# Performance work log

Measured on AMD Instinct MI355X. Metric: run time of the kernel, lower is better.

## Reference

```python
"""Hybrid bidirectional encoder trunk: interleaved S5 / RG-LRU token mixers, PEER product-key expert channel mixer,
DeepNorm post-LayerNorm, Gemma-3n style gated per-layer input embeddings.

Inputs:
  x_prompt (BATCH, SEQ, D_MODEL), x_sample (DEC_BATCH, DEC_SEQ, D_MODEL)
  p_prompt (DEPTH, BATCH, SEQ, PLE_DIM), p_sample (DEPTH, DEC_BATCH, DEC_SEQ, PLE_DIM)
  shared weights (see setup_inputs)
Outputs: (y_prompt (BATCH, SEQ, D_MODEL), y_sample (DEC_BATCH, DEC_SEQ, D_MODEL))
"""
import math
import jax, jax.numpy as jnp
from jax import lax

D_MODEL = 1024
BATCH = 8
SEQ = 4096
DEPTH = 2
DEC_BATCH = 16
DEC_SEQ = 2048

PLE_DIM = 256
N_MIXERS = 2
N_S5_LAYERS = (DEPTH + 1) // 2
N_RG_LAYERS = DEPTH // 2
S5_WIDTH = D_MODEL
S5_GROUP = 16
S5_GROUPS = S5_WIDTH // S5_GROUP
S5_STATE = 64
S5_DT_MIN = 1e-3
S5_DT_MAX = 1e-1
RG_WIDTH = D_MODEL
RG_BLOCKS = 4
RG_BLOCK = RG_WIDTH // RG_BLOCKS
RG_CONV = 4
RG_CONV_LEFT = 1
RG_C = 8.0
PEER_HEADS = 8
PEER_NKEYS = 128
PEER_EXPERTS = PEER_NKEYS * PEER_NKEYS
PEER_QDIM = 256
PEER_HALF = PEER_QDIM // 2
PEER_TOPK = 16
PEER_CHUNK = 512
ALPHA = (2 * DEPTH) ** 0.25
BETA = (8 * DEPTH) ** -0.25
LN_EPS = 1e-5


F32 = jnp.float32


def _layernorm(x, g, b):
    xf = x.astype(F32)
    mu = jnp.mean(xf, axis=-1, keepdims=True)
    var = jnp.mean(jnp.square(xf - mu), axis=-1, keepdims=True)
    return ((xf - mu) * lax.rsqrt(var + LN_EPS) * g.astype(F32) + b.astype(F32)).astype(x.dtype)


def _cplx_combine(left, right):
    a1r, a1i, b1r, b1i = left
    a2r, a2i, b2r, b2i = right
    return (a1r * a2r - a1i * a2i,
            a1r * a2i + a1i * a2r,
            a2r * b1r - a2i * b1i + b2r,
            a2r * b1i + a2i * b1r + b2i)


def _real_combine(left, right):
    a1, b1 = left
    a2, b2 = right
    return (a1 * a2, a2 * b1 + b2)


def _s5_direction(ug, lam_re, lam_im, log_step, b_re, b_im, c_re, c_im, reverse):
    L = ug.shape[1]
    step = jnp.exp(log_step.astype(F32))[:, None]
    lr = lam_re.astype(F32)
    li = lam_im.astype(F32)
    mag = jnp.exp(lr * step)
    ang = li * step
    ar = mag * jnp.cos(ang)
    ai = mag * jnp.sin(ang)
    den = lr * lr + li * li
    zr = ar - 1.0
    qr = (zr * lr + ai * li) / den
    qi = (ai * lr - zr * li) / den
    br = b_re.astype(F32)
    bi = b_im.astype(F32)
    bbr = qr[..., None] * br - qi[..., None] * bi
    bbi = qr[..., None] * bi + qi[..., None] * br
    bu_r = jnp.einsum('blgc,gpc->blgp', ug, bbr)
    bu_i = jnp.einsum('blgc,gpc->blgp', ug, bbi)
    a_r = jnp.broadcast_to(ar, (1, L) + ar.shape)
    a_i = jnp.broadcast_to(ai, (1, L) + ai.shape)
    _, _, h_r, h_i = lax.associative_scan(_cplx_combine, (a_r, a_i, bu_r, bu_i), reverse=reverse, axis=1)
    return (jnp.einsum('blgp,gcp->blgc', h_r, c_re.astype(F32))
            - jnp.einsum('blgp,gcp->blgc', h_i, c_im.astype(F32)))


def _s5_mixer(x, w_in, lam_re, lam_im, log_step, b_re, b_im, c_re, c_im, d_skip, w_glu):
    bsz, L, _ = x.shape
    u = (x @ w_in).astype(F32)
    ug = u.reshape(bsz, L, S5_GROUPS, S5_GROUP)
    y = (_s5_direction(ug, lam_re[0], lam_im[0], log_step[0], b_re[0], b_im[0], c_re[0], c_im[0], False)
         + _s5_direction(ug, lam_re[1], lam_im[1], log_step[1], b_re[1], b_im[1], c_re[1], c_im[1], True))
    y = y.reshape(bsz, L, S5_WIDTH) + d_skip.astype(F32) * u
    h = jax.nn.gelu(y).astype(x.dtype)
    val, gate = jnp.split(h @ w_glu, 2, axis=-1)
    return val * jax.nn.sigmoid(gate)


def _rg_direction(cf, cb, w_a, b_a, w_x, b_x, lam, reverse):
    shape = cf.shape
    r_gate = jax.nn.sigmoid(jnp.einsum('blhi,hij->blhj', cb, w_a.astype(F32)).reshape(shape) + b_a.astype(F32))
    i_gate = jax.nn.sigmoid(jnp.einsum('blhi,hij->blhj', cb, w_x.astype(F32)).reshape(shape) + b_x.astype(F32))
    log_a = -RG_C * r_gate * jax.nn.softplus(-lam.astype(F32))
    a = jnp.exp(log_a)
    b = jnp.sqrt(-jnp.expm1(2.0 * log_a)) * (i_gate * cf)
    _, h = lax.associative_scan(_real_combine, (a, b), reverse=reverse, axis=1)
    return h


def _rg_mixer(x, w_in, conv_w, conv_b, w_ga, b_ga, w_gx, b_gx, lam, w_out):
    bsz, L, _ = x.shape
    g, r = jnp.split(x @ w_in, 2, axis=-1)
    rp = jnp.pad(r, ((0, 0), (RG_CONV_LEFT, RG_CONV - 1 - RG_CONV_LEFT), (0, 0)))
    c = conv_b + sum(rp[:, k:k + L] * conv_w[k] for k in range(RG_CONV))
    cf = c.astype(F32)
    cb = cf.reshape(bsz, L, RG_BLOCKS, RG_BLOCK)
    h = (_rg_direction(cf, cb, w_ga[0], b_ga[0], w_gx[0], b_gx[0], lam[0], False)
         + _rg_direction(cf, cb, w_ga[1], b_ga[1], w_gx[1], b_gx[1], lam[1], True))
    y = h.astype(x.dtype) * jax.nn.gelu(g)
    return y @ w_out


def _peer(x, w_q, subkeys, u_tab, v_tab):
    bsz, L, D = x.shape
    T = bsz * L
    xt = x.reshape(T, D)
    q = (xt @ w_q).astype(F32).reshape(T, PEER_HEADS, 2, PEER_HALF)
    s = jnp.einsum('thcd,cnd->thcn', q, subkeys.astype(F32))
    sv, si = lax.top_k(s, PEER_TOPK)
    cand_s = (sv[:, :, 0, :, None] + sv[:, :, 1, None, :]).reshape(T, PEER_HEADS, PEER_TOPK * PEER_TOPK)
    cand_e = (si[:, :, 0, :, None] * PEER_NKEYS + si[:, :, 1, None, :]).reshape(T, PEER_HEADS, PEER_TOPK * PEER_TOPK)
    top_s, top_p = lax.top_k(cand_s, PEER_TOPK)
    experts = jnp.take_along_axis(cand_e, top_p, axis=-1).reshape(T, PEER_HEADS * PEER_TOPK)
    gates = jax.nn.softmax(top_s, axis=-1).reshape(T, PEER_HEADS * PEER_TOPK)
    chunk = math.gcd(T, PEER_CHUNK)
    n_blocks = T // chunk

    def expert_block(args):
        xc, ec, gc = args
        act = jax.nn.gelu(jnp.einsum('ckd,cd->ck', u_tab[ec], xc).astype(F32))
        return jnp.einsum('ck,ckd->cd', (gc * act).astype(xc.dtype), v_tab[ec])

    out = lax.map(expert_block, (xt.reshape(n_blocks, chunk, D),
                                 experts.reshape(n_blocks, chunk, PEER_HEADS * PEER_TOPK),
                                 gates.reshape(n_blocks, chunk, PEER_HEADS * PEER_TOPK)))
    return out.reshape(bsz, L, D)


def _trunk(x, p, s5, rg, ln, peer, ple):
    ln1_g, ln1_b, ln2_g, ln2_b = ln
    peer_w_q, peer_subkeys, peer_u, peer_v = peer
    ple_w_proj, ple_w_gate = ple
    for i in range(DEPTH):
        j = i // N_MIXERS
        if i % N_MIXERS == 0:
            mix = _s5_mixer(x, *(w[j] for w in s5))
        else:
            mix = _rg_mixer(x, *(w[j] for w in rg))
        x = _layernorm(ALPHA * x + mix, ln1_g[i], ln1_b[i])
        x = _layernorm(ALPHA * x + _peer(x, peer_w_q[i], peer_subkeys[i], peer_u[i], peer_v[i]), ln2_g[i], ln2_b[i])
        x = x + (p[i] @ ple_w_proj[i]) * jax.nn.sigmoid(x @ ple_w_gate[i])
    return x


def setup_inputs(seed: int = 0) -> dict:
    key = jax.random.key(seed)
    ks = jax.random.split(key, 40)

    def nrm(k, shape, scale):
        return jax.random.normal(k, shape, F32) * scale

    NA, NB, D = N_S5_LAYERS, N_RG_LAYERS, D_MODEL
    G, P, GC = S5_GROUPS, S5_STATE, S5_GROUP
    lam_im_base = math.pi * jnp.arange(P, dtype=F32)
    u_rg = jax.random.uniform(ks[10], (NB, 2, RG_WIDTH), F32, 0.9, 0.999)
    a_rg = u_rg ** (1.0 / RG_C)
    inputs = {
        'x_prompt': nrm(ks[0], (BATCH, SEQ, D), 1.0),
        'x_sample': nrm(ks[1], (DEC_BATCH, DEC_SEQ, D), 1.0),
        'p_prompt': nrm(ks[2], (DEPTH, BATCH, SEQ, PLE_DIM), 1.0),
        'p_sample': nrm(ks[3], (DEPTH, DEC_BATCH, DEC_SEQ, PLE_DIM), 1.0),
        's5_w_in': nrm(ks[4], (NA, D, S5_WIDTH), D ** -0.5),
        's5_lam_re': -0.5 + nrm(ks[5], (NA, 2, G, P), 0.01),
        's5_lam_im': lam_im_base + nrm(ks[6], (NA, 2, G, P), 0.01),
        's5_log_step': jax.random.uniform(ks[7], (NA, 2, G), F32, math.log(S5_DT_MIN), math.log(S5_DT_MAX)),
        's5_b_re': nrm(ks[8], (NA, 2, G, P, GC), (2 * GC) ** -0.5),
        's5_b_im': nrm(ks[9], (NA, 2, G, P, GC), (2 * GC) ** -0.5),
        's5_c_re': nrm(ks[11], (NA, 2, G, GC, P), (2 * P) ** -0.5),
        's5_c_im': nrm(ks[12], (NA, 2, G, GC, P), (2 * P) ** -0.5),
        's5_d': nrm(ks[13], (NA, S5_WIDTH), 1.0),
        's5_w_glu': jnp.concatenate([nrm(ks[14], (NA, S5_WIDTH, D), BETA * S5_WIDTH ** -0.5),
                                     nrm(ks[15], (NA, S5_WIDTH, D), S5_WIDTH ** -0.5)], axis=-1),
        'rg_w_in': nrm(ks[16], (NB, D, 2 * RG_WIDTH), D ** -0.5),
        'rg_conv_w': nrm(ks[17], (NB, RG_CONV, RG_WIDTH), RG_CONV ** -0.5),
        'rg_conv_b': nrm(ks[18], (NB, RG_WIDTH), 0.01),
        'rg_w_gate_a': nrm(ks[19], (NB, 2, RG_BLOCKS, RG_BLOCK, RG_BLOCK), RG_BLOCK ** -0.5),
        'rg_b_gate_a': nrm(ks[20], (NB, 2, RG_WIDTH), 0.01),
        'rg_w_gate_x': nrm(ks[21], (NB, 2, RG_BLOCKS, RG_BLOCK, RG_BLOCK), RG_BLOCK ** -0.5),
        'rg_b_gate_x': nrm(ks[22], (NB, 2, RG_WIDTH), 0.01),
        'rg_lambda': jnp.log(a_rg) - jnp.log1p(-a_rg),
        'rg_w_out': nrm(ks[23], (NB, RG_WIDTH, D), BETA * RG_WIDTH ** -0.5),
        'ln1_g': 1.0 + nrm(ks[24], (DEPTH, D), 0.01),
        'ln1_b': nrm(ks[25], (DEPTH, D), 0.01),
        'ln2_g': 1.0 + nrm(ks[26], (DEPTH, D), 0.01),
        'ln2_b': nrm(ks[27], (DEPTH, D), 0.01),
        'peer_w_q': nrm(ks[28], (DEPTH, D, PEER_HEADS * PEER_QDIM), D ** -0.5),
        'peer_subkeys': nrm(ks[29], (DEPTH, 2, PEER_NKEYS, PEER_HALF), PEER_HALF ** -0.5),
        'peer_u': nrm(ks[30], (DEPTH, PEER_EXPERTS, D), D ** -0.5),
        'peer_v': nrm(ks[31], (DEPTH, PEER_EXPERTS, D), BETA * PEER_HEADS ** -0.5),
        'ple_w_proj': nrm(ks[32], (DEPTH, PLE_DIM, D), PLE_DIM ** -0.5),
        'ple_w_gate': nrm(ks[33], (DEPTH, D, D), D ** -0.5),
    }
    return inputs


def reference(x_prompt, x_sample, p_prompt, p_sample,
              s5_w_in, s5_lam_re, s5_lam_im, s5_log_step, s5_b_re, s5_b_im, s5_c_re, s5_c_im, s5_d, s5_w_glu,
              rg_w_in, rg_conv_w, rg_conv_b, rg_w_gate_a, rg_b_gate_a, rg_w_gate_x, rg_b_gate_x, rg_lambda, rg_w_out,
              ln1_g, ln1_b, ln2_g, ln2_b,
              peer_w_q, peer_subkeys, peer_u, peer_v,
              ple_w_proj, ple_w_gate):
    s5 = (s5_w_in, s5_lam_re, s5_lam_im, s5_log_step, s5_b_re, s5_b_im, s5_c_re, s5_c_im, s5_d, s5_w_glu)
    rg = (rg_w_in, rg_conv_w, rg_conv_b, rg_w_gate_a, rg_b_gate_a, rg_w_gate_x, rg_b_gate_x, rg_lambda, rg_w_out)
    ln = (ln1_g, ln1_b, ln2_g, ln2_b)
    peer = (peer_w_q, peer_subkeys, peer_u, peer_v)
    ple = (ple_w_proj, ple_w_gate)
    y_prompt = _trunk(x_prompt, p_prompt, s5, rg, ln, peer, ple)
    y_sample = _trunk(x_sample, p_sample, s5, rg, ln, peer, ple)
    return (y_prompt, y_sample)
```

## Files before the change

### kernel.hip

```cpp
#include <hip/hip_runtime.h>
#include <hip/hip_cooperative_groups.h>
#include <cstdio>
namespace cg = cooperative_groups;

#ifndef COOP
#define COOP 1
#endif

typedef unsigned short u16;
typedef unsigned int u32;
using bf16x8 = __attribute__((ext_vector_type(8))) short;
using f32x4 = __attribute__((ext_vector_type(4))) float;
typedef float f2 __attribute__((ext_vector_type(2)));
typedef float v32f __attribute__((ext_vector_type(32)));
typedef float v16f __attribute__((ext_vector_type(16)));
typedef unsigned v6u __attribute__((ext_vector_type(6)));

#define DEVI __device__ __forceinline__

constexpr int TS = 32768;
constexpr float ALPHA = 1.41421356237309515f;
constexpr float LN_EPS = 1e-5f;
constexpr size_t MBy = 1ull << 20;

constexpr size_t OFF_WS5IN = 0;
constexpr size_t OFF_WGLU = 2 * MBy;
constexpr size_t OFF_WRGIN = 6 * MBy;
constexpr size_t OFF_WGATES = 10 * MBy;
constexpr size_t OFF_WRGOUT = 12 * MBy;
constexpr size_t OFF_WQ = 14 * MBy;
constexpr size_t OFF_SK = 22 * MBy;
constexpr size_t OFF_WPROJ = 23 * MBy;
constexpr size_t OFF_WPG = 24 * MBy;
constexpr size_t OFF_UB = 28 * MBy;
constexpr size_t OFF_VB = 60 * MBy;
constexpr size_t OFF_UB8 = OFF_UB;
constexpr size_t OFF_VB8 = OFF_UB + 16 * MBy;
constexpr size_t OFF_SCL = OFF_UB + 32 * MBy;
constexpr size_t OFF_ACT = 92 * MBy;
constexpr size_t OFF_XB = OFF_ACT;
constexpr size_t OFF_KEYS = OFF_ACT + 64 * MBy;
constexpr size_t OFF_IDX = OFF_ACT + 96 * MBy;
constexpr size_t OFF_GATE = OFF_ACT + 112 * MBy;
constexpr size_t OFF_SU = OFF_ACT + 128 * MBy;
constexpr size_t OFF_AP = OFF_ACT;
constexpr size_t OFF_HLOC = OFF_ACT + 104 * MBy;
constexpr size_t OFF_HB = OFF_ACT + 192 * MBy;
constexpr size_t OFF_GG = OFF_ACT;
constexpr size_t OFF_R = OFF_ACT + 64 * MBy;
constexpr size_t OFF_C = OFF_ACT + 128 * MBy;
constexpr size_t OFF_AB = OFF_ACT + 192 * MBy;
constexpr size_t OFF_AGG = OFF_ACT + 448 * MBy;
constexpr size_t OFF_CAR = OFF_ACT + 464 * MBy;
constexpr size_t OFF_BT1 = OFF_ACT + 472 * MBy;
constexpr size_t OFF_WST = OFF_BT1 + 48 * MBy;
constexpr size_t OFF_KTAB = OFF_WST + 16 * MBy;
constexpr size_t OFF_POW = OFF_KTAB + 4 * MBy;
constexpr size_t OFF_BBAR = OFF_POW + 3 * MBy;
constexpr size_t OFF_BAR = OFF_BBAR + 1 * MBy;
constexpr size_t WS_END = OFF_BAR + 1 * MBy;

constexpr int LDS_BYTES = 36864 + 32768;

struct Params {
  const float* in[33];
  float* out;
  unsigned char* ws;
};

DEVI u16 f2bf(float f) {
  u32 u = __float_as_uint(f);
  u += 0x7FFFu + ((u >> 16) & 1u);
  return (u16)(u >> 16);
}
DEVI float bf2f(u16 h) { return __uint_as_float(((u32)h) << 16); }
DEVI u32 pack2(float lo, float hi) { return (u32)f2bf(lo) | ((u32)f2bf(hi) << 16); }
DEVI float bflo(u32 w) { return __uint_as_float(w << 16); }
DEVI float bfhi(u32 w) { return __uint_as_float(w & 0xffff0000u); }
DEVI float sigmoid_(float x) { return __builtin_amdgcn_rcpf(1.f + __expf(-x)); }
DEVI float gelu_(float x) {
  float z = 0.7978845608028654f * (x + 0.044715f * x * x * x);
  return x * __builtin_amdgcn_rcpf(1.f + __expf(-2.f * z));
}
DEVI float softplus_(float x) { return fmaxf(x, 0.f) + log1pf(__expf(-fabsf(x))); }
DEVI void unpack8(const uint4& w, float* f) {
  f[0] = bflo(w.x); f[1] = bfhi(w.x); f[2] = bflo(w.y); f[3] = bfhi(w.y);
  f[4] = bflo(w.z); f[5] = bfhi(w.z); f[6] = bflo(w.w); f[7] = bfhi(w.w);
}
DEVI uint4 pack8(const float* f) {
  uint4 o; o.x = pack2(f[0], f[1]); o.y = pack2(f[2], f[3]); o.z = pack2(f[4], f[5]); o.w = pack2(f[6], f[7]);
  return o;
}

struct LdBF {
  const u16* base; int ld;
  typedef uint4 Raw;
  DEVI Raw load(int row, int k) const { return *reinterpret_cast<const uint4*>(base + (size_t)row * ld + k); }
// ... 49 lines not shown
#pragma unroll
      for (int j = 0; j < 4; ++j) bfr[j] = *reinterpret_cast<const bf16x8*>(Bs + (wn * 64 + j * 16 + lr) * 72 + ks * 32 + lq * 8);
#pragma unroll
      for (int i = 0; i < 4; ++i)
#pragma unroll
        for (int j = 0; j < 4; ++j) acc[i][j] = __builtin_amdgcn_mfma_f32_16x16x32_bf16(af[i], bfr[j], acc[i][j], 0, 0, 0);
    }
  }
  __syncthreads();
  ep(acc);
}

typedef __attribute__((address_space(3))) unsigned lds_u32;
template <class EP>
DEVI void gemm_tile_dma(const u16* A, const int lda, const u16* Bt, const int ldb, const int K, unsigned char* smem, EP ep) {
  const int tid = threadIdx.x, lane = tid & 63, wave = tid >> 6, wm = wave >> 1, wn = wave & 1;
  const int lr = lane & 15, lq = lane >> 4;
  f32x4 acc[4][4];
#pragma unroll
  for (int i = 0; i < 4; ++i)
#pragma unroll
    for (int j = 0; j < 4; ++j) acc[i][j] = f32x4{0.f, 0.f, 0.f, 0.f};
  const int rr = lane >> 3, qq = (lane & 7) ^ rr;
  const u16* ag = A + (size_t)(wave * 32 + rr) * lda + qq * 8;
  const u16* bg = Bt + (size_t)(wave * 32 + rr) * ldb + qq * 8;
  unsigned char* wbase = smem + wave * 4096;
#define GT_ISSUE(stage, kt)                                                                                              \
  do {                                                                                                                   \
    _Pragma("unroll") for (int j = 0; j < 4; ++j) {                                                                      \
      __builtin_amdgcn_global_load_lds((const unsigned*)(ag + (size_t)j * 8 * lda + (kt)),                               \
                                       (lds_u32*)(wbase + (stage) * 32768 + j * 1024), 16, 0, 0);                        \
      __builtin_amdgcn_global_load_lds((const unsigned*)(bg + (size_t)j * 8 * ldb + (kt)),                               \
                                       (lds_u32*)(wbase + (stage) * 32768 + 16384 + j * 1024), 16, 0, 0);                \
    }                                                                                                                    \
  } while (0)
  __syncthreads();
  GT_ISSUE(0, 0);
  const int sw = lr & 7;
  int it = 0;
  for (int kt = 0; kt < K; kt += 64, ++it) {
    asm volatile("s_waitcnt vmcnt(0)" ::: "memory");
    __syncthreads();
    if (kt + 64 < K) GT_ISSUE((it + 1) & 1, kt + 64);
    const unsigned char* As = smem + (it & 1) * 32768;
    const unsigned char* Bs = As + 16384;
#pragma unroll
    for (int ks = 0; ks < 2; ++ks) {
      bf16x8 af[4], bfr[4];
      const int ch = ((ks * 4 + lq) ^ sw) * 16;
#pragma unroll
      for (int i = 0; i < 4; ++i) af[i] = *reinterpret_cast<const bf16x8*>(As + (wm * 64 + i * 16 + lr) * 128 + ch);
#pragma unroll
      for (int j = 0; j < 4; ++j) bfr[j] = *reinterpret_cast<const bf16x8*>(Bs + (wn * 64 + j * 16 + lr) * 128 + ch);
#pragma unroll
      for (int i = 0; i < 4; ++i)
#pragma unroll
        for (int j = 0; j < 4; ++j) acc[i][j] = __builtin_amdgcn_mfma_f32_16x16x32_bf16(af[i], bfr[j], acc[i][j], 0, 0, 0);
    }
  }
#undef GT_ISSUE
  __syncthreads();
  ep(acc);
}

DEVI bool tile_map(int it, int nmt, int nnt, int& mt, int& nt) {
  const int xcd = blockIdx.x & 7, j = blockIdx.x >> 3;
  const int per = gridDim.x >> 3;
  const int slot = it * per + j;
  const int S = (slot >> 6) * 8 + xcd;
  const int nsn = nnt >> 3, nsm = nmt >> 3;
  if (S >= nsn * nsm) return false;
  const int sm = S / nsn, sn = S - sm * nsn;
  const int w = slot & 63;
  mt = sm * 8 + (w >> 3);
  nt = sn * 8 + (w & 7);
  return true;
}

template <int PERM>
DEVI void cvt_wt(const float* W, int K, int N, u16* out, int a0, int a1) {
  const int gsz = gridDim.x * 256, gtid = blockIdx.x * 256 + threadIdx.x;
  const int total = N * (K >> 3);
  for (int i = gtid; i < total; i += gsz) {
    const int n = i % N, kv = i / N;
    float v[8];
#pragma unroll
    for (int j = 0; j < 8; ++j) v[j] = W[(size_t)(kv * 8 + j) * N + n];
    int np = n;
    if (PERM == 1) { const int g = n >> 10, o = n & 1023; np = (o >> 4) * 32 + g * 16 + (o & 15); }
    if (PERM == 2) { np = a0 * 512 + (n >> 4) * 32 + a1 * 16 + (n & 15); }
    *reinterpret_cast<uint4*>(out + (size_t)np * K + kv * 8) = pack8(v);
  }
}

DEVI void cvt_plain(const float* src, u16* dst, size_t n8) {
  const size_t gsz = (size_t)gridDim.x * 256, gtid = (size_t)blockIdx.x * 256 + threadIdx.x;
  for (size_t i = gtid; i < n8; i += gsz) {
    const float4* q = reinterpret_cast<const float4*>(src + i * 8);
    float4 a = q[0], b = q[1];
    uint4 o; o.x = pack2(a.x, a.y); o.y = pack2(a.z, a.w); o.z = pack2(b.x, b.y); o.w = pack2(b.z, b.w);
    *reinterpret_cast<uint4*>(dst + i * 8) = o;
  }
}

DEVI void phase_setup(const Params& p) {
  unsigned char* ws = p.ws;
  cvt_wt<0>(p.in[4], 1024, 1024, (u16*)(ws + OFF_WS5IN), 0, 0);
  cvt_wt<1>(p.in[13], 1024, 2048, (u16*)(ws + OFF_WGLU), 0, 0);
  cvt_wt<0>(p.in[14], 1024, 2048, (u16*)(ws + OFF_WRGIN), 0, 0);
  for (int d = 0; d < 2; ++d)
// ... 50 lines not shown
    s += cer * bb.x - cei * bb.y;
  }
  return s;
}

DEVI void phase_setup2(const Params& p) {
  unsigned char* ws = p.ws;
  const int gsz = gridDim.x * 256, gtid = blockIdx.x * 256 + threadIdx.x;
  const float2* POW = (const float2*)(ws + OFF_POW);
  const float2* BBAR = (const float2*)(ws + OFF_BBAR);
  float* KTAB = (float*)(ws + OFF_KTAB);
  u16* WST = (u16*)(ws + OFF_WST);
  u16* BT1 = (u16*)(ws + OFF_BT1);
  for (int i = gtid; i < 64 * 63 * 256; i += gsz) {
    const int cp = i & 15, c = (i >> 4) & 15, ti = (i >> 8) % 63, g = i / (63 * 256);
    const int tau = ti - 31;
    float s = 0.f;
    if (tau >= 0) s += s5_kterm(p, POW, BBAR, 0, g, tau, c, cp);
    if (tau <= 0) s += s5_kterm(p, POW, BBAR, 1, g, -tau, c, cp);
    KTAB[i] = s;
  }
  for (int i = gtid; i < 64 * 256 * 64; i += gsz) {
    const int kv = i & 63, np = (i >> 6) & 255, g = i >> 14;
    const int d = np >> 7, ri = (np >> 6) & 1, pp = np & 63, s = kv >> 1, c0 = (kv & 1) * 8;
    const int npow = d ? s : 31 - s;
    const float2 e = POW[((size_t)(d * 64 + g) * 33 + npow) * 64 + pp];
    float v[8];
#pragma unroll
    for (int j = 0; j < 8; ++j) {
      const float2 bb = BBAR[((size_t)(d * 64 + g) * 64 + pp) * 16 + c0 + j];
      v[j] = ri ? (e.x * bb.y + e.y * bb.x) : (e.x * bb.x - e.y * bb.y);
    }
    *reinterpret_cast<uint4*>(WST + ((size_t)g * 256 + np) * 512 + kv * 8) = pack8(v);
  }
  for (int i = gtid; i < 64 * 512 * 32; i += gsz) {
    const int kv = i & 31, n = (i >> 5) & 511, g = i >> 14;
    const int t = n >> 4, c = n & 15, kk0 = kv * 8;
    const int d = kk0 >> 7, ri = (kk0 >> 6) & 1, p0 = kk0 & 63;
    const int npow = d ? 32 - t : t + 1;
    const int dg = d * 64 + g;
    float v[8];
#pragma unroll
    for (int j = 0; j < 8; ++j) {
      const int pp = p0 + j;
      const float Cr = p.in[10][((size_t)dg * 16 + c) * 64 + pp], Ci = p.in[11][((size_t)dg * 16 + c) * 64 + pp];
      const float2 e = POW[((size_t)dg * 33 + npow) * 64 + pp];
      v[j] = ri ? -(Cr * e.y + Ci * e.x) : (Cr * e.x - Ci * e.y);
    }
    *reinterpret_cast<uint4*>(BT1 + ((size_t)g * 512 + n) * 768 + 512 + kv * 8) = pack8(v);
  }
}

DEVI void phase_setup3(const Params& p) {
  const int gsz = gridDim.x * 256, gtid = blockIdx.x * 256 + threadIdx.x;
  const float* KTAB = (const float*)(p.ws + OFF_KTAB);
  u16* BT1 = (u16*)(p.ws + OFF_BT1);
  for (int i = gtid; i < 64 * 512 * 64; i += gsz) {
    const int kv = i & 63, n = (i >> 6) & 511, g = i >> 15;
    const int t = n >> 4, c = n & 15, s = kv >> 1, c0 = (kv & 1) * 8;
    const float* src = KTAB + (((size_t)g * 63 + (t - s + 31)) * 16 + c) * 16 + c0;
    float v[8];
#pragma unroll
    for (int j = 0; j < 8; ++j) v[j] = src[j];
    *reinterpret_cast<uint4*>(BT1 + ((size_t)g * 512 + n) * 768 + kv * 8) = pack8(v);
  }
}

DEVI void phase_s5_in(const Params& p, int s, unsigned char* smem) {
  const float* X = p.in[s];
  const u16* Wt = (const u16*)(p.ws + OFF_WS5IN);
  u16* AP = (u16*)(p.ws + OFF_AP);
  const int lane = threadIdx.x & 63, wave = threadIdx.x >> 6, wm = wave >> 1, wn = wave & 1;
  for (int it = 0, mt, nt; tile_map(it, 256, 8, mt, nt); ++it) {
    const int m0 = mt * 128, n0 = nt * 128;
    LdF32 al{X + (size_t)m0 * 1024, 1024};
    LdBF bl{Wt + (size_t)n0 * 1024, 1024};
    gemm_tile(al, bl, 1024, smem, [&](f32x4 (&acc)[4][4]) {
#pragma unroll
      for (int i = 0; i < 4; ++i)
#pragma unroll
        for (int j = 0; j < 4; ++j)
#pragma unroll
          for (int r = 0; r < 4; ++r) {
            const int row = m0 + wm * 64 + i * 16 + (lane >> 4) * 4 + r;
            const int col = n0 + wn * 64 + j * 16 + (lane & 15);
            AP[((size_t)(col >> 4) * 1024 + (row >> 5)) * 768 + (row & 31) * 16 + (col & 15)] = f2bf(acc[i][j][r]);
          }
    });
  }
}

DEVI void phase_s5_state(const Params& p, unsigned char* smem) {
  const u16* AP = (const u16*)(p.ws + OFF_AP);
  const u16* WST = (const u16*)(p.ws + OFF_WST);
  float* HLOC = (float*)(p.ws + OFF_HLOC);
  const int lane = threadIdx.x & 63, wave = threadIdx.x >> 6, wm = wave >> 1, wn = wave & 1;
  for (int tile = blockIdx.x; tile < 64 * 16; tile += gridDim.x) {
    const int g = tile >> 4, m0 = ((tile >> 1) & 7) * 128, n0 = (tile & 1) * 128;
    gemm_tile_dma(AP + ((size_t)g * 1024 + m0) * 768, 768, WST + ((size_t)g * 256 + n0) * 512, 512, 512, smem, [&](f32x4 (&acc)[4][4]) {
#pragma unroll
      for (int i = 0; i < 4; ++i)
#pragma unroll
        for (int j = 0; j < 4; ++j)
#pragma unroll
          for (int r = 0; r < 4; ++r) {
            const int row = m0 + wm * 64 + i * 16 + (lane >> 4) * 4 + r;
            const int col = n0 + wn * 64 + j * 16 + (lane & 15);
            HLOC[((size_t)g * 1024 + row) * 256 + col] = acc[i][j][r];
          }
    });
  }
}

DEVI void phase_s5_cscan(const Params& p, int s) {
  const int L = s ? 2048 : 4096;
  const int nseq = TS / L, nch = L / 32;
  u16* AP = (u16*)(p.ws + OFF_AP);
  const float* HLOC = (const float*)(p.ws + OFF_HLOC);
  const float2* POW = (const float2*)(p.ws + OFF_POW);
  const int gsz = gridDim.x * 256, gtid = blockIdx.x * 256 + threadIdx.x;
  for (int i = gtid; i < 64 * nseq * 128; i += gsz) {
    const int pp = i & 63, d = (i >> 6) & 1, g = (i >> 7) & 63, seq = i >> 13;
    const float2 e = POW[((size_t)(d * 64 + g) * 33 + 32) * 64 + pp];
    float Hr = 0.f, Hi = 0.f;
#pragma unroll 4
    for (int j = 0; j < nch; ++j) {
      const int chunk = seq * nch + (d ? (nch - 1 - j) : j);
      u16* ap = AP + ((size_t)g * 1024 + chunk) * 768 + 512 + d * 128 + pp;
      ap[0] = f2bf(Hr);
      ap[64] = f2bf(Hi);
      const float* hl = HLOC + ((size_t)g * 1024 + chunk) * 256 + d * 128 + pp;
      const float a = hl[0], b = hl[64];
      const float nHr = e.x * Hr - e.y * Hi + a;
      const float nHi = e.x * Hi + e.y * Hr + b;
      Hr = nHr; Hi = nHi;
    }
  }
}

DEVI void phase_s5_main(const Params& p, unsigned char* smem) {
  const u16* AP = (const u16*)(p.ws + OFF_AP);
  const u16* BT1 = (const u16*)(p.ws + OFF_BT1);
  u16* HB = (u16*)(p.ws + OFF_HB);
  const float* dsk = p.in[12];
  const int lane = threadIdx.x & 63, wave = threadIdx.x >> 6, wm = wave >> 1, wn = wave & 1;
  for (int tile = blockIdx.x; tile < 64 * 32; tile += gridDim.x) {
    const int g = tile >> 5, m0 = ((tile >> 2) & 7) * 128, n0 = (tile & 3) * 128;
    gemm_tile_dma(AP + ((size_t)g * 1024 + m0) * 768, 768, BT1 + ((size_t)g * 512 + n0) * 768, 768, 768, smem, [&](f32x4 (&acc)[4][4]) {
      const float dv = dsk[g * 16 + (lane & 15)];
#pragma unroll
      for (int i = 0; i < 4; ++i)
#pragma unroll
        for (int j = 0; j < 4; ++j)
#pragma unroll
          for (int r = 0; r < 4; ++r) {
            const int chunk = m0 + wm * 64 + i * 16 + (lane >> 4) * 4 + r;
            const int n = n0 + wn * 64 + j * 16 + (lane & 15);
            const float u = bf2f(AP[((size_t)g * 1024 + chunk) * 768 + n]);
            const float y = acc[i][j][r] + dv * u;
            HB[((size_t)chunk * 32 + (n >> 4)) * 1024 + g * 16 + (lane & 15)] = f2bf(gelu_(y));
          }
    });
  }
}

DEVI void phase_s5_glu(const Params& p, int s, unsigned char* smem) {
  const u16* HB = (const u16*)(p.ws + OFF_HB);
  const u16* Wt = (const u16*)(p.ws + OFF_WGLU);
  const float* Xin = p.in[s];
  float* Xo = p.out + (size_t)s * TS * 1024;
  const int lane = threadIdx.x & 63, wave = threadIdx.x >> 6, wm = wave >> 1, wn = wave & 1;
  for (int it = 0, mt, nt; tile_map(it, 256, 16, mt, nt); ++it) {
    const int m0 = mt * 128, n0 = nt * 128;
    gemm_tile_dma(HB + (size_t)m0 * 1024, 1024, Wt + (size_t)n0 * 1024, 1024, 1024, smem, [&](f32x4 (&acc)[4][4]) {
#pragma unroll
      for (int i = 0; i < 4; ++i)
#pragma unroll
        for (int jj = 0; jj < 4; jj += 2)
// ... 128 lines not shown
      f32x4 sc[4][4];
#pragma unroll
      for (int i = 0; i < 4; ++i)
#pragma unroll
        for (int j = 0; j < 4; ++j) sc[i][j] = f32x4{0.f, 0.f, 0.f, 0.f};
      const u16* skc = SK + (size_t)c * 128 * 128;
#pragma unroll
      for (int ks = 0; ks < 4; ++ks) {
        bf16x8 af[4], bfr[4];
#pragma unroll
        for (int i = 0; i < 4; ++i) af[i] = *reinterpret_cast<const bf16x8*>(Qs + (wm * 64 + i * 16 + lr) * 136 + ks * 32 + lq * 8);
#pragma unroll
        for (int j = 0; j < 4; ++j) bfr[j] = *reinterpret_cast<const bf16x8*>(skc + (size_t)(wn * 64 + j * 16 + lr) * 128 + ks * 32 + lq * 8);
#pragma unroll
        for (int i = 0; i < 4; ++i)
#pragma unroll
          for (int j = 0; j < 4; ++j) sc[i][j] = __builtin_amdgcn_mfma_f32_16x16x32_bf16(af[i], bfr[j], sc[i][j], 0, 0, 0);
      }
      __syncthreads();
#pragma unroll
      for (int i = 0; i < 4; ++i)
#pragma unroll
        for (int j = 0; j < 4; ++j)
#pragma unroll
          for (int r = 0; r < 4; ++r) {
            const int n = wn * 64 + j * 16 + lr;
            Sk[(wm * 64 + i * 16 + lq * 4 + r) * 129 + n] = enc_key(sc[i][j][r], n);
          }
      __syncthreads();
      if (tid < 128) {
        u32 top[16];
#pragma unroll
        for (int k = 0; k < 16; ++k) top[k] = 0u;
#pragma unroll 4
        for (int n = 0; n < 128; ++n) {
          u32 v = Sk[tid * 129 + n];
#pragma unroll
          for (int k = 0; k < 16; ++k) {
            const u32 hi = max(top[k], v);
            v = min(top[k], v);
            top[k] = hi;
          }
        }
        uint4* dst = reinterpret_cast<uint4*>(KEYS + ((size_t)(m0 + tid) * 16 + hc) * 16);
        dst[0] = uint4{top[0], top[1], top[2], top[3]};
        dst[1] = uint4{top[4], top[5], top[6], top[7]};
        dst[2] = uint4{top[8], top[9], top[10], top[11]};
        dst[3] = uint4{top[12], top[13], top[14], top[15]};
      }
    });
  }
}

DEVI void phase_peer_route(const Params& p) {
  const u32* KEYS = (const u32*)(p.ws + OFF_KEYS);
  int* IDX = (int*)(p.ws + OFF_IDX);
  float* GATE = (float*)(p.ws + OFF_GATE);
  float* SU = (float*)(p.ws + OFF_SU);
  const float* SCL = (const float*)(p.ws + OFF_SCL);
  const int gsz = gridDim.x * 256, gtid = blockIdx.x * 256 + threadIdx.x;
  for (int i = gtid; i < TS * 8; i += gsz) {
    const uint4* src = reinterpret_cast<const uint4*>(KEYS + (size_t)i * 32);
    u32 kk[32];
#pragma unroll
    for (int q = 0; q < 8; ++q) { const uint4 w = src[q]; kk[q * 4] = w.x; kk[q * 4 + 1] = w.y; kk[q * 4 + 2] = w.z; kk[q * 4 + 3] = w.w; }
    float s0[16], s1[16]; int i0[16], i1[16];
#pragma unroll
    for (int k = 0; k < 16; ++k) { s0[k] = dec_key(kk[k], i0[k]); s1[k] = dec_key(kk[16 + k], i1[k]); }
    float top[16];
#pragma unroll
    for (int k = 0; k < 16; ++k) top[k] = -3.0e38f;
#pragma unroll
    for (int k1 = 0; k1 < 16; ++k1)
#pragma unroll
      for (int k2 = 0; k2 < 16; ++k2)
        if ((k1 + 1) * (k2 + 1) <= 16) {
          float v = s0[k1] + s1[k2];
#pragma unroll
          for (int k = 0; k < 16; ++k) {
            const float hi = fmaxf(top[k], v);
            v = fminf(top[k], v);
            top[k] = hi;
          }
        }
    const float thr = top[15], mx = top[0];
    float den = 0.f;
#pragma unroll
    for (int k = 0; k < 16; ++k) den += __expf(top[k] - mx);
    const float inv = 1.f / den;
    int cnt = 0;
    int* idst = IDX + (size_t)i * 16;
    float* gdst = GATE + (size_t)i * 16;
    float* sdst = SU + (size_t)i * 16;
#pragma unroll
    for (int k1 = 0; k1 < 16; ++k1)
#pragma unroll
      for (int k2 = 0; k2 < 16; ++k2)
        if ((k1 + 1) * (k2 + 1) <= 16) {
          const float v = s0[k1] + s1[k2];
          if (v >= thr && cnt < 16) {
            const int e = i0[k1] * 128 + i1[k2];
            idst[cnt] = e;
            gdst[cnt] = __expf(v - mx) * inv * SCL[16384 + e];
            sdst[cnt] = SCL[e];
            ++cnt;
          }
        }
// ... 78 lines not shown
        const float keep = b4 ? dq[k + 2] : dq[k], send = b4 ? dq[k] : dq[k + 2];
        d2[k] = keep + __shfl_xor(send, 16);
      }
      {
        const float keep = b3 ? d2[1] : d2[0], send = b3 ? d2[0] : d2[1];
        d1 = keep + __shfl_xor(send, 8);
      }
      d1 += __shfl_xor(d1, 4);
      d1 += __shfl_xor(d1, 2);
      d1 += __shfl_xor(d1, 1);
      const int qmine = (b4 ? 2 : 0) + (b3 ? 1 : 0);
      const int srcl = (e0 & 63) + 2 * qmine + hs;
      const float suv = __shfl(sus, srcl), gvv = __shfl(gvs, srcl);
      const float w = gvv * gelu_(d1 * suv);
#pragma unroll
      for (int q = 0; q < 4; ++q) {
        const float wq = __shfl(w, (lane & 32) | ((q >> 1) << 4) | ((q & 1) << 3));
        const v32f v = dec6(cv[q]);
#pragma unroll
        for (int k = 0; k < 32; ++k) o[k] = fmaf(wq, v[k], o[k]);
      }
    }
    float sm = 0.f;
#pragma unroll
    for (int k = 0; k < 32; ++k) { o[k] += __shfl_xor(o[k], 32); o[k] = ALPHA * x[k] + o[k]; sm += o[k]; }
#pragma unroll
    for (int m = 16; m >= 1; m >>= 1) sm += __shfl_xor(sm, m);
    const float mu = sm * (1.f / 1024.f);
    float sq = 0.f;
#pragma unroll
    for (int k = 0; k < 32; ++k) { const float dd = o[k] - mu; sq += dd * dd; }
#pragma unroll
    for (int m = 16; m >= 1; m >>= 1) sq += __shfl_xor(sq, m);
    const float rs = rsqrtf(sq * (1.f / 1024.f) + LN_EPS);
    if (hs == 0) {
      const int c0 = ll * 32;
#pragma unroll
      for (int j = 0; j < 4; ++j) {
        float r[8];
#pragma unroll
        for (int k = 0; k < 8; ++k) r[k] = (o[j * 8 + k] - mu) * rs * gam[c0 + j * 8 + k] + bet[c0 + j * 8 + k];
        float4* dp = reinterpret_cast<float4*>(X + (size_t)t * 1024 + c0 + j * 8);
        dp[0] = float4{r[0], r[1], r[2], r[3]};
        dp[1] = float4{r[4], r[5], r[6], r[7]};
        *reinterpret_cast<uint4*>(XB + (size_t)t * 1024 + c0 + j * 8) = pack8(r);
      }
    }
  }
}

DEVI void phase_ple(const Params& p, int s, int layer, unsigned char* smem) {
  float* X = p.out + (size_t)s * TS * 1024;
  const u16* XB = (const u16*)(p.ws + OFF_XB);
  const float* P = p.in[2 + s] + (size_t)layer * TS * 256;
  const u16* Wp = (const u16*)(p.ws + OFF_WPROJ) + (size_t)layer * 1024 * 256;
  const u16* Wg = (const u16*)(p.ws + OFF_WPG) + (size_t)layer * 1024 * 1024;
  const int lane = threadIdx.x & 63, wave = threadIdx.x >> 6, wm = wave >> 1, wn = wave & 1;
  for (int it = 0, mt, nt; tile_map(it, 256, 8, mt, nt); ++it) {
    const int m0 = mt * 128, n0 = nt * 128;
    u32* pkl = reinterpret_cast<u32*>(smem + 36864) + threadIdx.x;
    gemm_tile_dma(XB + (size_t)m0 * 1024, 1024, Wg + (size_t)n0 * 1024, 1024, 1024, smem, [&](f32x4 (&acc)[4][4]) {
#pragma unroll
      for (int i = 0; i < 4; ++i)
#pragma unroll
        for (int j = 0; j < 4; ++j) {
          pkl[((i * 4 + j) * 2 + 0) * 256] = pack2(sigmoid_(acc[i][j][0]), sigmoid_(acc[i][j][1]));
          pkl[((i * 4 + j) * 2 + 1) * 256] = pack2(sigmoid_(acc[i][j][2]), sigmoid_(acc[i][j][3]));
        }
    });
    {
      LdF32 al{P + (size_t)m0 * 256, 256};
      LdBF bl{Wp + (size_t)n0 * 256, 256};
      gemm_tile(al, bl, 256, smem, [&](f32x4 (&acc)[4][4]) {
#pragma unroll
        for (int i = 0; i < 4; ++i)
#pragma unroll
          for (int j = 0; j < 4; ++j)
#pragma unroll
            for (int r = 0; r < 4; ++r) {
              const int row = m0 + wm * 64 + i * 16 + (lane >> 4) * 4 + r;
              const int col = n0 + wn * 64 + j * 16 + (lane & 15);
              const u32 w = pkl[((i * 4 + j) * 2 + (r >> 1)) * 256];
              const float sg = (r & 1) ? bfhi(w) : bflo(w);
              const size_t idx = (size_t)row * 1024 + col;
              X[idx] = X[idx] + acc[i][j][r] * sg;
            }
      });
    }
  }
}

DEVI void phase_rg_in(const Params& p, int s, unsigned char* smem) {
  const float* X = p.out + (size_t)s * TS * 1024;
  const u16* Wt = (const u16*)(p.ws + OFF_WRGIN);
  u16* GG = (u16*)(p.ws + OFF_GG);
  u16* R = (u16*)(p.ws + OFF_R);
  const int lane = threadIdx.x & 63, wave = threadIdx.x >> 6, wm = wave >> 1, wn = wave & 1;
  for (int it = 0, mt, nt; tile_map(it, 256, 16, mt, nt); ++it) {
    const int m0 = mt * 128, n0 = nt * 128;
    LdF32 al{X + (size_t)m0 * 1024, 1024};
    LdBF bl{Wt + (size_t)n0 * 1024, 1024};
    gemm_tile(al, bl, 1024, smem, [&](f32x4 (&acc)[4][4]) {
#pragma unroll
      for (int i = 0; i < 4; ++i)
#pragma unroll
        for (int j = 0; j < 4; ++j)
#pragma unroll
          for (int r = 0; r < 4; ++r) {
            const int row = m0 + wm * 64 + i * 16 + (lane >> 4) * 4 + r;
            const int col = n0 + wn * 64 + j * 16 + (lane & 15);
            if (n0 < 1024) GG[(size_t)row * 1024 + col] = f2bf(gelu_(acc[i][j][r]));
            else R[(size_t)row * 1024 + col - 1024] = f2bf(acc[i][j][r]);
          }
    });
  }
}

DEVI void phase_rg_conv(const Params& p, int s) {
  const int L = s ? 2048 : 4096;
  const u16* R = (const u16*)(p.ws + OFF_R);
  u16* C = (u16*)(p.ws + OFF_C);
  const float* cw = p.in[15];
  const float* cb = p.in[16];
  const int gsz = gridDim.x * 256, gtid = blockIdx.x * 256 + threadIdx.x;
  for (int i = gtid; i < TS * 128; i += gsz) {
    const int t = i >> 7, cv = (i & 127) * 8;
    const int pos = t & (L - 1);
    float acc[8];
#pragma unroll
    for (int j = 0; j < 8; ++j) acc[j] = cb[cv + j];
#pragma unroll
    for (int k = 0; k < 4; ++k) {
      const int pp = pos + k - 1;
      if (pp >= 0 && pp < L) {
        float rv[8];
        unpack8(*reinterpret_cast<const uint4*>(R + (size_t)(t + k - 1) * 1024 + cv), rv);
#pragma unroll
        for (int j = 0; j < 8; ++j) acc[j] = fmaf(rv[j], cw[k * 1024 + cv + j], acc[j]);
      }
    }
    *reinterpret_cast<uint4*>(C + (size_t)i * 8) = pack8(acc);
  }
}

DEVI void phase_rg_gates(const Params& p, unsigned char* smem) {
  const u16* C = (const u16*)(p.ws + OFF_C);
  const u16* Wt = (const u16*)(p.ws + OFF_WGATES);
  u32* AB = (u32*)(p.ws + OFF_AB);
  const float* ba = p.in[18];
  const float* bx = p.in[20];
  const float* lam = p.in[21];
  const int lane = threadIdx.x & 63, wave = threadIdx.x >> 6, wm = wave >> 1, wn = wave & 1;
  for (int it = 0, mt, nt32; tile_map(it, 256, 32, mt, nt32); ++it) {
    const int m0 = mt * 128, h = nt32 >> 3, nt = nt32 & 7, n0 = nt * 128;
    gemm_tile_dma(C + (size_t)m0 * 1024 + h * 256, 1024, Wt + ((size_t)h * 1024 + n0) * 256, 256, 256, smem, [&](f32x4 (&acc)[4][4]) {
// ... 1 lines not shown
      for (int jj = 0; jj < 4; jj += 2) {
        const int nb = n0 + wn * 64 + jj * 16;
        const int d = nb >> 9;
        const int ch = h * 256 + ((nb & 511) >> 5) * 16 + (lane & 15);
        const float bav = ba[d * 1024 + ch], bxv = bx[d * 1024 + ch];
        const float sp8 = -8.f * softplus_(-lam[d * 1024 + ch]);
#pragma unroll
        for (int i = 0; i < 4; ++i)
#pragma unroll
          for (int r = 0; r < 4; ++r) {
            const int row = m0 + wm * 64 + i * 16 + (lane >> 4) * 4 + r;
            const float rg = sigmoid_(acc[i][jj][r] + bav);
            const float ig = sigmoid_(acc[i][jj + 1][r] + bxv);
            const float la = sp8 * rg;
            const float cval = bf2f(C[(size_t)row * 1024 + ch]);
            const float b = __builtin_amdgcn_sqrtf(fmaxf(1.f - __expf(2.f * la), 0.f)) * ig * cval;
            AB[((size_t)row * 2 + d) * 1024 + ch] = pack2(la, b);
            if (r == 3) __builtin_amdgcn_sched_barrier(0);
          }
      }
    });
  }
}

DEVI void phase_rg_agg(const Params& p) {
  const u32* AB = (const u32*)(p.ws + OFF_AB);
  float2* AGG = (float2*)(p.ws + OFF_AGG);
  const int gsz = gridDim.x * 256, gtid = blockIdx.x * 256 + threadIdx.x;
  for (int i = gtid; i < 1024 * 2 * 1024; i += gsz) {
    const int ch = i & 1023, d = (i >> 10) & 1, chunk = i >> 11;
    const int c0 = chunk * 32;
    float h = 0.f, LA = 0.f;
#pragma unroll 8
    for (int k = 0; k < 32; ++k) {
      const int t = d ? (c0 + 31 - k) : (c0 + k);
      const u32 w = AB[((size_t)t * 2 + d) * 1024 + ch];
      const float la = bflo(w), b = bfhi(w);
      h = __expf(la) * h + b;
      LA += la;
    }
    AGG[((size_t)d * 1024 + chunk) * 1024 + ch] = float2{LA, h};
  }
}

DEVI void phase_rg_carry(const Params& p, int s) {
  const int L = s ? 2048 : 4096;
  const int nseq = TS / L, nch = L / 32;
  const float2* AGG = (const float2*)(p.ws + OFF_AGG);
  float* CAR = (float*)(p.ws + OFF_CAR);
  const int gsz = gridDim.x * 256, gtid = blockIdx.x * 256 + threadIdx.x;
  for (int i = gtid; i < nseq * 2 * 1024; i += gsz) {
    const int ch = i & 1023, d = (i >> 10) & 1, seq = i >> 11;
    float H = 0.f;
    for (int k = 0; k < nch; ++k) {
      const int chunk = seq * nch + (d ? (nch - 1 - k) : k);
      const size_t idx = ((size_t)d * 1024 + chunk) * 1024 + ch;
      CAR[idx] = H;
      const float2 ag = AGG[idx];
      H = __expf(ag.x) * H + ag.y;
    }
  }
}

DEVI void phase_rg_final(const Params& p) {
  const u32* AB = (const u32*)(p.ws + OFF_AB);
  const float* CAR = (const float*)(p.ws + OFF_CAR);
  const u16* GG = (const u16*)(p.ws + OFF_GG);
  u16* Y = (u16*)(p.ws + OFF_R);
  const int gsz = gridDim.x * 256, gtid = blockIdx.x * 256 + threadIdx.x;
  for (int i = gtid; i < 1024 * 1024; i += gsz) {
    const int ch = i & 1023, chunk = i >> 10;
    const int c0 = chunk * 32;
    float hf[32];
    float h = CAR[((size_t)chunk) * 1024 + ch];
#pragma unroll
    for (int k = 0; k < 32; ++k) {
      const u32 w = AB[((size_t)(c0 + k) * 2 + 0) * 1024 + ch];
      h = __expf(bflo(w)) * h + bfhi(w);
      hf[k] = h;
    }
    h = CAR[((size_t)1024 + chunk) * 1024 + ch];
#pragma unroll
    for (int k = 31; k >= 0; --k) {
      const u32 w = AB[((size_t)(c0 + k) * 2 + 1) * 1024 + ch];
      h = __expf(bflo(w)) * h + bfhi(w);
      const size_t idx = (size_t)(c0 + k) * 1024 + ch;
      Y[idx] = f2bf((hf[k] + h) * bf2f(GG[idx]));
    }
  }
}

DEVI void phase_rg_out(const Params& p, int s, unsigned char* smem) {
  float* X = p.out + (size_t)s * TS * 1024;
  const u16* Y = (const u16*)(p.ws + OFF_R);
  const u16* Wt = (const u16*)(p.ws + OFF_WRGOUT);
  const int lane = threadIdx.x & 63, wave = threadIdx.x >> 6, wm = wave >> 1, wn = wave & 1;
  for (int it = 0, mt, nt; tile_map(it, 256, 8, mt, nt); ++it) {
    const int m0 = mt * 128, n0 = nt * 128;
    gemm_tile_dma(Y + (size_t)m0 * 1024, 1024, Wt + (size_t)n0 * 1024, 1024, 1024, smem, [&](f32x4 (&acc)[4][4]) {
#pragma unroll
      for (int i = 0; i < 4; ++i)
#pragma unroll
        for (int j = 0; j < 4; ++j)
#pragma unroll
          for (int r = 0; r < 4; ++r) {
            const int row = m0 + wm * 64 + i * 16 + (lane >> 4) * 4 + r;
            const int col = n0 + wn * 64 + j * 16 + (lane & 15);
            const size_t idx = (size_t)row * 1024 + col;
            X[idx] = ALPHA * X[idx] + acc[i][j][r];
          }
    });
  }
}

constexpr int NPS = 22;
constexpr int NSETUP = 3;
constexpr int NPHASE = NSETUP + 2 * NPS;

template <int PH>
DEVI void run_phase(const Params& p, unsigned char* smem) {
  if constexpr (PH == 0) {
    phase_setup(p);
  } else if constexpr (PH == 1) {
    phase_setup2(p);
  } else if constexpr (PH == 2) {
    phase_setup3(p);
  } else {
    constexpr int s = (PH - NSETUP) / NPS, q = (PH - NSETUP) % NPS;
    if constexpr (q == 0) phase_s5_in(p, s, smem);
    else if constexpr (q == 1) phase_s5_state(p, smem);
    else if constexpr (q == 2) phase_s5_cscan(p, s);
    else if constexpr (q == 3) phase_s5_main(p, smem);
    else if constexpr (q == 4) phase_s5_glu(p, s, smem);
    else if constexpr (q == 5) phase_ln1_tables(p, s, 0, smem);
    else if constexpr (q == 6) phase_peer_q(p, 0, smem);
    else if constexpr (q == 7) phase_peer_route(p);
    else if constexpr (q == 8) phase_peer_gather(p, s, 0);
    else if constexpr (q == 9) phase_ple(p, s, 0, smem);
    else if constexpr (q == 10) phase_rg_in(p, s, smem);
    else if constexpr (q == 11) phase_rg_conv(p, s);
    else if constexpr (q == 12) phase_rg_gates(p, smem);
    else if constexpr (q == 13) phase_rg_agg(p);
    else if constexpr (q == 14) phase_rg_carry(p, s);
    else if constexpr (q == 15) phase_rg_final(p);
    else if constexpr (q == 16) phase_rg_out(p, s, smem);
    else if constexpr (q == 17) phase_ln1_tables(p, s, 1, smem);
    else if constexpr (q == 18) phase_peer_q(p, 1, smem);
    else if constexpr (q == 19) phase_peer_route(p);
    else if constexpr (q == 20) phase_peer_gather(p, s, 1);
    else if constexpr (q == 21) phase_ple(p, s, 1, smem);
  }
}

#define XB_TMO      128
#define XB_XCNT(j)  (256  + 64 * (j))
#define XB_XSUB(j)  (1280 + 64 * (j))
#define XB_XGEN(j)  (2304 + 64 * (j))
#define XB_TOP      3328
#define XB_TOPGEN   3392
#define XCD_BAR_WORDS 3456
#define XB_SPIN_CAP (1u << 18)
#define LAS __attribute__((address_space(3)))
DEVI unsigned xb_ld(unsigned* p) { return __hip_atomic_load(p, __ATOMIC_RELAXED, __HIP_MEMORY_SCOPE_AGENT); }
DEVI unsigned xb_add(unsigned* p, unsigned v) { return __hip_atomic_fetch_add(p, v, __ATOMIC_RELAXED, __HIP_MEMORY_SCOPE_AGENT); }
DEVI unsigned xb_xcc_id() { return (unsigned)__builtin_amdgcn_s_getreg((3 << 11) | 20) & 0xFu; }
#define XB_SPIN(cond, bar) do { unsigned _sp = 0; while (cond) { __builtin_amdgcn_s_sleep(1); \
    if ((++_sp & 255u) == 0u) { if (xb_ld(&(bar)[XB_TMO])) break; if (_sp > XB_SPIN_CAP) { atomicAdd(&(bar)[XB_TMO], 1u); break; } } } } while (0)
struct XcdBarrier { unsigned* bar; unsigned x; volatile LAS unsigned* st; };
DEVI XcdBarrier xcd_barrier_post(unsigned* bar, volatile LAS unsigned* st) {
  XcdBarrier b; b.bar = bar; b.x = xb_xcc_id(); b.st = st;
  if (threadIdx.x == 0) (void)xb_add(&bar[XB_XCNT(b.x)], 1u);
  return b;
}
DEVI void xcd_barrier_complete(unsigned* bar, unsigned x, unsigned& nloc, unsigned& nx) {
  const unsigned G = gridDim.x * gridDim.y * gridDim.z;
  unsigned sum, cnt, mine, sp = 0u;
  for (;;) {
    sum = 0u; cnt = 0u; mine = 0u;
#pragma unroll
    for (unsigned j = 0; j < 16; ++j) { const unsigned c = xb_ld(&bar[XB_XCNT(j)]); sum += c; cnt += (c > 0u) ? 1u : 0u; mine = (j == x) ? c : mine; }
    if (sum == G) break;
    __builtin_amdgcn_s_sleep(1);
    if ((++sp & 255u) == 0u) { if (xb_ld(&bar[XB_TMO])) break; if (sp > XB_SPIN_CAP) { atomicAdd(&bar[XB_TMO], 1u); break; } }
  }
  nloc = mine > 0u ? mine : 1u; nx = cnt > 0u ? cnt : 1u;
}
DEVI void xcd_barrier(const XcdBarrier& b) {
  asm volatile("s_waitcnt vmcnt(0)" ::: "memory");
  __syncthreads();
  if (threadIdx.x == 0) {
    unsigned* bar = b.bar;
    __builtin_amdgcn_s_waitcnt(0);
    unsigned nloc = b.st[0], nx = b.st[1];
    if (nloc == 0u) { xcd_barrier_complete(bar, b.x, nloc, nx); b.st[0] = nloc; b.st[1] = nx; }
    const unsigned old = xb_add(&bar[XB_XSUB(b.x)], 1u);
    const unsigned gen = old / nloc;
    if (old + 1u == (gen + 1u) * nloc) {
      __builtin_amdgcn_fence(__ATOMIC_RELEASE, "agent");
      asm volatile("s_waitcnt vmcnt(0)" ::: "memory");
      const unsigned og = xb_add(&bar[XB_TOP], 1u);
      const unsigned tg = og / nx;
// ... 78 lines not shown
```

Measured before the change: 9.168 ms.

## Pre-convert fp32 GEMM A operands to bf16 so GEMMs use the DMA tile path

The fp32 inputs (x, per-layer embeddings, and the residual after layer 0) are converted to bf16 buffers in earlier phases that already sweep the data: setup, peer_route, and the PLE epilogue. The s5_in, rg_in and PLE GEMMs can then use the DMA-based bf16 tile loader instead of the fp32-converting loader. The PLE gate tile is kept in registers rather than LDS. The change also raises MFMA wave priority and unrolls the two scan loops further. In exchange it adds extra bf16 writes and workspace, and it raises register pressure in the PLE epilogue.

```diff
diff --git a/kernel.hip b/kernel.hip
--- a/kernel.hip
+++ b/kernel.hip
@@ -43,6 +43,9 @@
 constexpr size_t OFF_IDX = OFF_ACT + 96 * MBy;
 constexpr size_t OFF_GATE = OFF_ACT + 112 * MBy;
 constexpr size_t OFF_SU = OFF_ACT + 128 * MBy;
+constexpr size_t OFF_PB = OFF_ACT + 144 * MBy;
+constexpr size_t OFF_XB2 = OFF_ACT + 192 * MBy;
+constexpr size_t OFF_XIN = OFF_ACT + 256 * MBy;
 constexpr size_t OFF_AP = OFF_ACT;
 constexpr size_t OFF_HLOC = OFF_ACT + 104 * MBy;
 constexpr size_t OFF_HB = OFF_ACT + 192 * MBy;
@@ -198,10 +201,12 @@
       for (int i = 0; i < 4; ++i) af[i] = *reinterpret_cast<const bf16x8*>(As + (wm * 64 + i * 16 + lr) * 128 + ch);
 #pragma unroll
       for (int j = 0; j < 4; ++j) bfr[j] = *reinterpret_cast<const bf16x8*>(Bs + (wn * 64 + j * 16 + lr) * 128 + ch);
+      __builtin_amdgcn_s_setprio(1);
 #pragma unroll
       for (int i = 0; i < 4; ++i)
 #pragma unroll
         for (int j = 0; j < 4; ++j) acc[i][j] = __builtin_amdgcn_mfma_f32_16x16x32_bf16(af[i], bfr[j], acc[i][j], 0, 0, 0);
+      __builtin_amdgcn_s_setprio(0);
     }
   }
 #undef GT_ISSUE
@@ -358,6 +363,7 @@
 }
 
 DEVI void phase_setup3(const Params& p) {
+  cvt_plain(p.in[0], (u16*)(p.ws + OFF_XIN), (size_t)TS * 1024 / 8);
   const int gsz = gridDim.x * 256, gtid = blockIdx.x * 256 + threadIdx.x;
   const float* KTAB = (const float*)(p.ws + OFF_KTAB);
   u16* BT1 = (u16*)(p.ws + OFF_BT1);
@@ -373,15 +379,13 @@
 }
 
 DEVI void phase_s5_in(const Params& p, int s, unsigned char* smem) {
-  const float* X = p.in[s];
+  const u16* XIN = (const u16*)(p.ws + OFF_XIN);
   const u16* Wt = (const u16*)(p.ws + OFF_WS5IN);
   u16* AP = (u16*)(p.ws + OFF_AP);
   const int lane = threadIdx.x & 63, wave = threadIdx.x >> 6, wm = wave >> 1, wn = wave & 1;
   for (int it = 0, mt, nt; tile_map(it, 256, 8, mt, nt); ++it) {
     const int m0 = mt * 128, n0 = nt * 128;
-    LdF32 al{X + (size_t)m0 * 1024, 1024};
-    LdBF bl{Wt + (size_t)n0 * 1024, 1024};
-    gemm_tile(al, bl, 1024, smem, [&](f32x4 (&acc)[4][4]) {
+    gemm_tile_dma(XIN + (size_t)m0 * 1024, 1024, Wt + (size_t)n0 * 1024, 1024, 1024, smem, [&](f32x4 (&acc)[4][4]) {
 #pragma unroll
       for (int i = 0; i < 4; ++i)
 #pragma unroll
@@ -429,7 +433,7 @@
     const int pp = i & 63, d = (i >> 6) & 1, g = (i >> 7) & 63, seq = i >> 13;
     const float2 e = POW[((size_t)(d * 64 + g) * 33 + 32) * 64 + pp];
     float Hr = 0.f, Hi = 0.f;
-#pragma unroll 4
+#pragma unroll 8
     for (int j = 0; j < nch; ++j) {
       const int chunk = seq * nch + (d ? (nch - 1 - j) : j);
       u16* ap = AP + ((size_t)g * 1024 + chunk) * 768 + 512 + d * 128 + pp;
@@ -664,7 +668,8 @@
   }
 }
 
-DEVI void phase_peer_route(const Params& p) {
+DEVI void phase_peer_route(const Params& p, int s, int layer) {
+  cvt_plain(p.in[2 + s] + (size_t)layer * TS * 256, (u16*)(p.ws + OFF_PB), (size_t)TS * 256 / 8);
   const u32* KEYS = (const u32*)(p.ws + OFF_KEYS);
   int* IDX = (int*)(p.ws + OFF_IDX);
   float* GATE = (float*)(p.ws + OFF_GATE);
@@ -849,55 +854,53 @@
 DEVI void phase_ple(const Params& p, int s, int layer, unsigned char* smem) {
   float* X = p.out + (size_t)s * TS * 1024;
   const u16* XB = (const u16*)(p.ws + OFF_XB);
-  const float* P = p.in[2 + s] + (size_t)layer * TS * 256;
+  const u16* PB = (const u16*)(p.ws + OFF_PB);
+  u16* XB2 = (u16*)(p.ws + OFF_XB2);
   const u16* Wp = (const u16*)(p.ws + OFF_WPROJ) + (size_t)layer * 1024 * 256;
   const u16* Wg = (const u16*)(p.ws + OFF_WPG) + (size_t)layer * 1024 * 1024;
   const int lane = threadIdx.x & 63, wave = threadIdx.x >> 6, wm = wave >> 1, wn = wave & 1;
   for (int it = 0, mt, nt; tile_map(it, 256, 8, mt, nt); ++it) {
     const int m0 = mt * 128, n0 = nt * 128;
-    u32* pkl = reinterpret_cast<u32*>(smem + 36864) + threadIdx.x;
+    u32 pk[4][4][2];
     gemm_tile_dma(XB + (size_t)m0 * 1024, 1024, Wg + (size_t)n0 * 1024, 1024, 1024, smem, [&](f32x4 (&acc)[4][4]) {
 #pragma unroll
       for (int i = 0; i < 4; ++i)
 #pragma unroll
         for (int j = 0; j < 4; ++j) {
-          pkl[((i * 4 + j) * 2 + 0) * 256] = pack2(sigmoid_(acc[i][j][0]), sigmoid_(acc[i][j][1]));
-          pkl[((i * 4 + j) * 2 + 1) * 256] = pack2(sigmoid_(acc[i][j][2]), sigmoid_(acc[i][j][3]));
+          pk[i][j][0] = pack2(sigmoid_(acc[i][j][0]), sigmoid_(acc[i][j][1]));
+          pk[i][j][1] = pack2(sigmoid_(acc[i][j][2]), sigmoid_(acc[i][j][3]));
         }
     });
-    {
-      LdF32 al{P + (size_t)m0 * 256, 256};
-      LdBF bl{Wp + (size_t)n0 * 256, 256};
-      gemm_tile(al, bl, 256, smem, [&](f32x4 (&acc)[4][4]) {
-#pragma unroll
-        for (int i = 0; i < 4; ++i)
-#pragma unroll
-          for (int j = 0; j < 4; ++j)
-#pragma unroll
-            for (int r = 0; r < 4; ++r) {
-              const int row = m0 + wm * 64 + i * 16 + (lane >> 4) * 4 + r;
-              const int col = n0 + wn * 64 + j * 16 + (lane & 15);
-              const u32 w = pkl[((i * 4 + j) * 2 + (r >> 1)) * 256];
-              const float sg = (r & 1) ? bfhi(w) : bflo(w);
-              const size_t idx = (size_t)row * 1024 + col;
-              X[idx] = X[idx] + acc[i][j][r] * sg;
-            }
-      });
-    }
-  }
+    gemm_tile_dma(PB + (size_t)m0 * 256, 256, Wp + (size_t)n0 * 256, 256, 256, smem, [&](f32x4 (&acc)[4][4]) {
+#pragma unroll
+      for (int i = 0; i < 4; ++i)
+#pragma unroll
+        for (int j = 0; j < 4; ++j)
+#pragma unroll
+          for (int r = 0; r < 4; ++r) {
+            const int row = m0 + wm * 64 + i * 16 + (lane >> 4) * 4 + r;
+            const int col = n0 + wn * 64 + j * 16 + (lane & 15);
+            const u32 w = pk[i][j][r >> 1];
+            const float sg = (r & 1) ? bfhi(w) : bflo(w);
+            const size_t idx = (size_t)row * 1024 + col;
+            const float v = X[idx] + acc[i][j][r] * sg;
+            X[idx] = v;
+            if (layer == 0) XB2[idx] = f2bf(v);
+          }
+    });
+  }
+  if (layer == 1 && s == 0) cvt_plain(p.in[1], (u16*)(p.ws + OFF_XIN), (size_t)TS * 1024 / 8);
 }
 
 DEVI void phase_rg_in(const Params& p, int s, unsigned char* smem) {
-  const float* X = p.out + (size_t)s * TS * 1024;
+  const u16* XB2 = (const u16*)(p.ws + OFF_XB2);
   const u16* Wt = (const u16*)(p.ws + OFF_WRGIN);
   u16* GG = (u16*)(p.ws + OFF_GG);
   u16* R = (u16*)(p.ws + OFF_R);
   const int lane = threadIdx.x & 63, wave = threadIdx.x >> 6, wm = wave >> 1, wn = wave & 1;
   for (int it = 0, mt, nt; tile_map(it, 256, 16, mt, nt); ++it) {
     const int m0 = mt * 128, n0 = nt * 128;
-    LdF32 al{X + (size_t)m0 * 1024, 1024};
-    LdBF bl{Wt + (size_t)n0 * 1024, 1024};
-    gemm_tile(al, bl, 1024, smem, [&](f32x4 (&acc)[4][4]) {
+    gemm_tile_dma(XB2 + (size_t)m0 * 1024, 1024, Wt + (size_t)n0 * 1024, 1024, 1024, smem, [&](f32x4 (&acc)[4][4]) {
 #pragma unroll
       for (int i = 0; i < 4; ++i)
 #pragma unroll
@@ -1005,6 +1008,7 @@
   for (int i = gtid; i < nseq * 2 * 1024; i += gsz) {
     const int ch = i & 1023, d = (i >> 10) & 1, seq = i >> 11;
     float H = 0.f;
+#pragma unroll 8
     for (int k = 0; k < nch; ++k) {
       const int chunk = seq * nch + (d ? (nch - 1 - k) : k);
       const size_t idx = ((size_t)d * 1024 + chunk) * 1024 + ch;
@@ -1087,7 +1091,7 @@
     else if constexpr (q == 4) phase_s5_glu(p, s, smem);
     else if constexpr (q == 5) phase_ln1_tables(p, s, 0, smem);
     else if constexpr (q == 6) phase_peer_q(p, 0, smem);
-    else if constexpr (q == 7) phase_peer_route(p);
+    else if constexpr (q == 7) phase_peer_route(p, s, 0);
     else if constexpr (q == 8) phase_peer_gather(p, s, 0);
     else if constexpr (q == 9) phase_ple(p, s, 0, smem);
     else if constexpr (q == 10) phase_rg_in(p, s, smem);
@@ -1099,7 +1103,7 @@
     else if constexpr (q == 16) phase_rg_out(p, s, smem);
     else if constexpr (q == 17) phase_ln1_tables(p, s, 1, smem);
     else if constexpr (q == 18) phase_peer_q(p, 1, smem);
-    else if constexpr (q == 19) phase_peer_route(p);
+    else if constexpr (q == 19) phase_peer_route(p, s, 1);
     else if constexpr (q == 20) phase_peer_gather(p, s, 1);
     else if constexpr (q == 21) phase_ple(p, s, 1, smem);
   }
```

After: 9.027 ms. About the same (-1.5%).
